# Kernel tuning notes

Hardware: AMD Instinct MI355X
Metric: run time of the kernel (lower is better)

## Reference

```python
import jax, jax.numpy as jnp
from jax import lax
import numpy as np

D_MODEL = 1024
BATCH = 32
SEQ = 2048
DEPTH = 1
DEC_BATCH = 4
DEC_SEQ = 8192

F32 = jnp.float32
RMS_EPS = 1e-6
N_MEM = 256
MLA_HEADS = 8
MLA_NOPE = 64
MLA_ROPE = 32
MLA_QK = MLA_NOPE + MLA_ROPE
MLA_V = 64
Q_LORA = 384
KV_LORA = 256
ROPE_THETA = 10000.0
Q_BLOCK = 128
RW_HEADS = 8
RW_HEAD = 64
RW_DIM = RW_HEADS * RW_HEAD
DECAY_LORA = 64
AAA_LORA = 64
GATE_LORA = 128
RW_COLS = 3 * RW_DIM + 2 * DECAY_LORA + 2 * AAA_LORA + GATE_LORA
LNX_EPS = 64e-5
X_HEADS = 4
X_HEAD = 128
X_DIM = X_HEADS * X_HEAD
N_BRANCH = 3
MLA_COLS = Q_LORA + KV_LORA + MLA_ROPE
IN_COLS = MLA_COLS + RW_COLS + X_DIM + N_BRANCH * D_MODEL
D_FF = 2816


def rms_norm(x, g, eps=RMS_EPS):
    xf = x.astype(F32)
    y = xf * lax.rsqrt(jnp.mean(xf * xf, axis=-1, keepdims=True) + eps)
    return (y * g.astype(F32)).astype(x.dtype)


def shift_prev(x):
    return jnp.pad(x, ((0, 0), (1, 0), (0, 0)))[:, :-1]


def shift_next(x):
    return jnp.pad(x, ((0, 0), (0, 1), (0, 0)))[:, 1:]


def rope(x, T):
    half = MLA_ROPE // 2
    inv = jnp.power(ROPE_THETA, -jnp.arange(half, dtype=F32) / half)
    ang = jnp.arange(T, dtype=F32)[:, None] * inv[None, :]
    cos = jnp.cos(ang)[None, :, None, :]
    sin = jnp.sin(ang)[None, :, None, :]
    x1 = x[..., :half].astype(F32)
    x2 = x[..., half:].astype(F32)
    return jnp.concatenate([x1 * cos - x2 * sin, x2 * cos + x1 * sin], axis=-1).astype(x.dtype)


def blocked_attention(q, k, v, scale):
    B, T, H, Dq = q.shape
    nb = T // Q_BLOCK
    qb = jnp.moveaxis(q.reshape(B, nb, Q_BLOCK, H, Dq), 1, 0)

    def one(qblk):
        s = jnp.einsum('bqhd,bkhd->bhqk', qblk, k).astype(F32) * scale
        p = jax.nn.softmax(s, axis=-1)
        return jnp.einsum('bhqk,bkhd->bqhd', p.astype(v.dtype), v)

    o = lax.map(one, qb)
    return jnp.moveaxis(o, 0, 1).reshape(B, T, H, v.shape[-1])


def wkv7_scan(r, decay, k, v, kk, b, reverse):
    B, T, H, N = r.shape
    xs = tuple(jnp.moveaxis(a, 1, 0) for a in (r, decay, k, v, kk, b))

    def step(S, inp):
        r_t, w_t, k_t, v_t, kk_t, b_t = inp
        sa = jnp.einsum('bhvk,bhk->bhv', S, kk_t)
        S = S * w_t[:, :, None, :] - sa[..., None] * b_t[:, :, None, :] + v_t[..., None] * k_t[:, :, None, :]
        y = jnp.einsum('bhvk,bhk->bhv', S, r_t)
        return S, y

    S0 = jnp.zeros((B, H, N, N), F32)
    _, ys = lax.scan(step, S0, xs, reverse=reverse)
    return jnp.moveaxis(ys, 0, 1)


def rwkv7_direction(r, k, v, kk, wl, al, w0, w2, a0, a2, k_a, r_k, reverse):
    B, T, _ = r.shape
    hs = lambda t: t.reshape(B, T, RW_HEADS, RW_HEAD)
    w = -jax.nn.softplus(-(w0.astype(F32) + jnp.tanh(wl) @ w2.astype(F32))) - 0.5
    decay = jnp.exp(-jnp.exp(w))
    a = jax.nn.sigmoid(a0.astype(F32) + al @ a2.astype(F32))
    kd = k * (1.0 + (a - 1.0) * k_a.astype(F32))
    rh, kdh, vh = hs(r), hs(kd), hs(v)
    y = wkv7_scan(rh, hs(decay), kdh, vh, kk, kk * hs(a), reverse)
    bonus = jnp.sum(rh * kdh * r_k.astype(F32), axis=-1, keepdims=True) * vh
    return y + bonus


def encoder_layer(x, mem, p, l):
    B, T, _ = x.shape
    h = rms_norm(x, p['norm_mix_g'][l])
    proj = h @ p['w_in'][l]
    idx = [int(i) for i in np.cumsum([Q_LORA, KV_LORA, MLA_ROPE, RW_COLS, X_DIM])]
    c_q, c_kv, k_r, rw, xq, gate_logits = jnp.split(proj, idx, axis=-1)

    H = MLA_HEADS
    q = (rms_norm(c_q, p['q_norm_g'][l]) @ p['w_uq'][l]).reshape(B, T, H, MLA_QK)
    kv = (rms_norm(c_kv, p['kv_norm_g'][l]) @ p['w_ukv'][l]).reshape(B, T, H, MLA_NOPE + MLA_V)
    k_nope, v_a = kv[..., :MLA_NOPE], kv[..., MLA_NOPE:]
    k = jnp.concatenate([k_nope, jnp.broadcast_to(k_r[:, :, None, :], (B, T, H, MLA_ROPE))], axis=-1)
    q = rms_norm(q, p['mla_qn_g'][l])
    k = rms_norm(k, p['mla_kn_g'][l])
    q = jnp.concatenate([q[..., :MLA_NOPE], rope(q[..., MLA_NOPE:], T)], axis=-1)
    k = jnp.concatenate([k[..., :MLA_NOPE], rope(k[..., MLA_NOPE:], T)], axis=-1)
    o_a = blocked_attention(q, k, v_a, MLA_QK ** -0.5).reshape(B, T, H * MLA_V) @ p['w_o_a'][l]

    rwf = rw.astype(F32)
    rwf = rwf + p['mu_prev'][l].astype(F32) * (shift_prev(rwf) - rwf) + p['mu_next'][l].astype(F32) * (shift_next(rwf) - rwf)
    idx2 = [int(i) for i in np.cumsum([RW_DIM, RW_DIM, RW_DIM, DECAY_LORA, DECAY_LORA, AAA_LORA, AAA_LORA])]
    r7, k7, v7, wl_f, wl_b, al_f, al_b, gl = jnp.split(rwf, idx2, axis=-1)
    kk = (k7 * p['k_k'][l].astype(F32)).reshape(B, T, RW_HEADS, RW_HEAD)
    kk = kk / jnp.maximum(jnp.sqrt(jnp.sum(kk * kk, axis=-1, keepdims=True)), 1e-12)
    y_f = rwkv7_direction(r7, k7, v7, kk, wl_f, al_f, p['w0_f'][l], p['w2_f'][l], p['a0_f'][l], p['a2_f'][l], p['k_a'][l], p['r_k'][l], False)
    y_b = rwkv7_direction(r7, k7, v7, kk, wl_b, al_b, p['w0_b'][l], p['w2_b'][l], p['a0_b'][l], p['a2_b'][l], p['k_a'][l], p['r_k'][l], True)
    y7 = y_f + y_b
    mu = jnp.mean(y7, axis=-1, keepdims=True)
    var = jnp.mean(jnp.square(y7 - mu), axis=-1, keepdims=True)
    y7 = ((y7 - mu) * lax.rsqrt(var + LNX_EPS)).reshape(B, T, RW_DIM)
    y7 = y7 * p['lnx_g'][l].astype(F32) + p['lnx_b'][l].astype(F32)
    g7 = jax.nn.sigmoid(gl) @ p['g2'][l].astype(F32)
    o_b = (y7 * g7).astype(x.dtype) @ p['w_o_b'][l]

    m = rms_norm(mem, p['mem_norm_g'][l])
    mkv = (m @ p['w_mkv'][l]).reshape(B, N_MEM, X_HEADS, 2 * X_HEAD)
    mk, mv = mkv[..., :X_HEAD], mkv[..., X_HEAD:]
    xqh = rms_norm(xq.reshape(B, T, X_HEADS, X_HEAD), p['x_qn_g'][l])
    mk = rms_norm(mk, p['x_kn_g'][l])
    s = jnp.einsum('bqhd,bkhd->bhqk', xqh, mk).astype(F32) * (X_HEAD ** -0.5)
    pr = jax.nn.softmax(s, axis=-1)
    o_c = jnp.einsum('bhqk,bkhd->bqhd', pr.astype(mv.dtype), mv).reshape(B, T, X_DIM) @ p['w_o_c'][l]

    gates = jax.nn.sigmoid(gate_logits.astype(F32)).reshape(B, T, N_BRANCH, D_MODEL).astype(x.dtype)
    merged = gates[:, :, 0] * o_a + gates[:, :, 1] * o_b + gates[:, :, 2] * o_c
    x = x + merged @ p['w_out'][l]

    h2 = rms_norm(x, p['norm_ffn_g'][l])
    up = h2 @ p['w_up'][l]
    u_gate, u_val = up[..., :D_FF], up[..., D_FF:]
    cw = p['conv_w'][l]
    c = cw[0] * shift_prev(u_gate) + cw[1] * u_gate + cw[2] * shift_next(u_gate) + p['conv_b'][l]
    act = jax.nn.gelu(c, approximate=False) * u_val
    return x + act @ p['w_down'][l]


def setup_inputs(seed: int = 0) -> dict:
    key = jax.random.key(seed)
    ks = iter(jax.random.split(key, 64))

    def nrm(shape, scale):
        return jax.random.normal(next(ks), shape, F32) * scale

    def gain(shape):
        return 1.0 + nrm(shape, 0.1)

    L = DEPTH
    return {
        'x_prompt': nrm((BATCH, SEQ, D_MODEL), 1.0),
        'x_sample': nrm((DEC_BATCH, DEC_SEQ, D_MODEL), 1.0),
        'mem_prompt': nrm((BATCH, N_MEM, D_MODEL), 1.0),
        'mem_sample': nrm((DEC_BATCH, N_MEM, D_MODEL), 1.0),
        'norm_mix_g': gain((L, D_MODEL)),
        'w_in': nrm((L, D_MODEL, IN_COLS), D_MODEL ** -0.5),
        'q_norm_g': gain((L, Q_LORA)),
        'w_uq': nrm((L, Q_LORA, MLA_HEADS * MLA_QK), Q_LORA ** -0.5),
        'kv_norm_g': gain((L, KV_LORA)),
        'w_ukv': nrm((L, KV_LORA, MLA_HEADS * (MLA_NOPE + MLA_V)), KV_LORA ** -0.5),
        'mla_qn_g': gain((L, MLA_QK)),
        'mla_kn_g': gain((L, MLA_QK)),
        'w_o_a': nrm((L, MLA_HEADS * MLA_V, D_MODEL), (MLA_HEADS * MLA_V) ** -0.5),
        'mu_prev': 0.3 + nrm((L, RW_COLS), 0.1),
        'mu_next': 0.3 + nrm((L, RW_COLS), 0.1),
        'w0_f': -2.0 + nrm((L, RW_DIM), 1.0),
        'w2_f': nrm((L, DECAY_LORA, RW_DIM), 0.5 * DECAY_LORA ** -0.5),
        'a0_f': nrm((L, RW_DIM), 0.1),
        'a2_f': nrm((L, AAA_LORA, RW_DIM), 0.5 * AAA_LORA ** -0.5),
        'w0_b': -2.0 + nrm((L, RW_DIM), 1.0),
        'w2_b': nrm((L, DECAY_LORA, RW_DIM), 0.5 * DECAY_LORA ** -0.5),
        'a0_b': nrm((L, RW_DIM), 0.1),
        'a2_b': nrm((L, AAA_LORA, RW_DIM), 0.5 * AAA_LORA ** -0.5),
        'g2': nrm((L, GATE_LORA, RW_DIM), GATE_LORA ** -0.5),
        'k_k': 0.85 + nrm((L, RW_DIM), 0.05),
        'k_a': 1.0 + nrm((L, RW_DIM), 0.1),
        'r_k': nrm((L, RW_HEADS, RW_HEAD), 0.1),
        'lnx_g': gain((L, RW_DIM)),
        'lnx_b': nrm((L, RW_DIM), 0.02),
        'w_o_b': nrm((L, RW_DIM, D_MODEL), RW_DIM ** -0.5),
        'mem_norm_g': gain((L, D_MODEL)),
        'w_mkv': nrm((L, D_MODEL, 2 * X_DIM), D_MODEL ** -0.5),
        'x_qn_g': gain((L, X_HEAD)),
        'x_kn_g': gain((L, X_HEAD)),
        'w_o_c': nrm((L, X_DIM, D_MODEL), X_DIM ** -0.5),
        'w_out': nrm((L, D_MODEL, D_MODEL), D_MODEL ** -0.5),
        'norm_ffn_g': gain((L, D_MODEL)),
        'w_up': nrm((L, D_MODEL, 2 * D_FF), D_MODEL ** -0.5),
        'conv_w': nrm((L, 3, D_FF), 3 ** -0.5),
        'conv_b': nrm((L, D_FF), 0.02),
        'w_down': nrm((L, D_FF, D_MODEL), D_FF ** -0.5),
    }


def reference(x_prompt, x_sample, mem_prompt, mem_sample, norm_mix_g, w_in, q_norm_g, w_uq, kv_norm_g, w_ukv,
              mla_qn_g, mla_kn_g, w_o_a, mu_prev, mu_next, w0_f, w2_f, a0_f, a2_f, w0_b, w2_b, a0_b, a2_b,
              g2, k_k, k_a, r_k, lnx_g, lnx_b, w_o_b, mem_norm_g, w_mkv, x_qn_g, x_kn_g, w_o_c, w_out,
              norm_ffn_g, w_up, conv_w, conv_b, w_down):
    p = dict(norm_mix_g=norm_mix_g, w_in=w_in, q_norm_g=q_norm_g, w_uq=w_uq, kv_norm_g=kv_norm_g, w_ukv=w_ukv,
             mla_qn_g=mla_qn_g, mla_kn_g=mla_kn_g, w_o_a=w_o_a, mu_prev=mu_prev, mu_next=mu_next,
             w0_f=w0_f, w2_f=w2_f, a0_f=a0_f, a2_f=a2_f, w0_b=w0_b, w2_b=w2_b, a0_b=a0_b, a2_b=a2_b,
             g2=g2, k_k=k_k, k_a=k_a, r_k=r_k, lnx_g=lnx_g, lnx_b=lnx_b, w_o_b=w_o_b,
             mem_norm_g=mem_norm_g, w_mkv=w_mkv, x_qn_g=x_qn_g, x_kn_g=x_kn_g, w_o_c=w_o_c, w_out=w_out,
             norm_ffn_g=norm_ffn_g, w_up=w_up, conv_w=conv_w, conv_b=conv_b, w_down=w_down)
    y_prompt = x_prompt
    y_sample = x_sample
    for l in range(DEPTH):
        y_prompt = encoder_layer(y_prompt, mem_prompt, p, l)
        y_sample = encoder_layer(y_sample, mem_sample, p, l)
    return (y_prompt, y_sample)
```

## Files before the change

### kernel.hip

```cpp
#include <hip/hip_runtime.h>
#include <hip/hip_cooperative_groups.h>
#include <cstdio>
#include <cstdint>
namespace cg = cooperative_groups;

typedef unsigned short u16;
typedef __attribute__((ext_vector_type(8))) short bf16x8;
typedef __attribute__((ext_vector_type(16))) float f32x16;

#ifndef MEGA
#define MEGA 1
#endif

constexpr int NT = 98304;
constexpr int NTP = 65536;
constexpr int NMEMROWS = 9216;
constexpr int NTHREADS = 256;
constexpr int LDS_BYTES = 73728;

constexpr size_t OFF_CTL = 0;
constexpr size_t OFF_WIN = 4096;
constexpr size_t OFF_WUQ = OFF_WIN + (size_t)6272 * 1024 * 2;
constexpr size_t OFF_WUKV = OFF_WUQ + (size_t)768 * 384 * 2;
constexpr size_t OFF_WOA = OFF_WUKV + (size_t)1024 * 256 * 2;
// ... 111 lines not shown
}

template <bool SINGLE = false, bool DEEP = true>
__device__ __forceinline__ void gemm_main(Acc& acc, u16* lds, const u16* pa0, const u16* pa1, const u16* pa2,
                                          const u16* pa3, const u16* pb0, const u16* pb1, const u16* pb2,
                                          const u16* pb3, int K) {
  const int tid = threadIdx.x;
  const int lr = tid >> 3, lk = (tid & 7) * 8;
  uint4 xa0, xa1, xa2, xa3, xb0, xb1, xb2, xb3;
  uint4 ya0, ya1, ya2, ya3, yb0, yb1, yb2, yb3;
  const int nk = K >> 6;
#define GLOAD(S, k0)                                                                         \
  S##a0 = *(const uint4*)(pa0 + (k0) + lk); S##a1 = *(const uint4*)(pa1 + (k0) + lk);         \
  S##a2 = *(const uint4*)(pa2 + (k0) + lk); S##a3 = *(const uint4*)(pa3 + (k0) + lk);         \
  S##b0 = *(const uint4*)(pb0 + (k0) + lk); S##b1 = *(const uint4*)(pb1 + (k0) + lk);         \
  S##b2 = *(const uint4*)(pb2 + (k0) + lk); S##b3 = *(const uint4*)(pb3 + (k0) + lk);
#define SSTORE(S, b)                                                                         \
  {                                                                                          \
    u16* A_ = lds + (b) * (2 * LTILE) + lr * LROW + lk;                                      \
    u16* B_ = A_ + LTILE;                                                                    \
    *(uint4*)(A_) = S##a0; *(uint4*)(A_ + 32 * LROW) = S##a1;                                \
    *(uint4*)(A_ + 64 * LROW) = S##a2; *(uint4*)(A_ + 96 * LROW) = S##a3;                    \
    *(uint4*)(B_) = S##b0; *(uint4*)(B_ + 32 * LROW) = S##b1;                                \
    *(uint4*)(B_ + 64 * LROW) = S##b2; *(uint4*)(B_ + 96 * LROW) = S##b3;                    \
  }
  if (!DEEP) {
    GLOAD(x, 0)
    SSTORE(x, 0)
    __syncthreads();
    for (int kt = 0; kt < nk; kt++) {
      if (kt + 1 < nk) { GLOAD(x, (kt + 1) * 64) }
      gemm_compute(acc, lds, SINGLE ? 0 : (kt & 1));
      if (SINGLE) __syncthreads();
      if (kt + 1 < nk) { SSTORE(x, SINGLE ? 0 : ((kt + 1) & 1)) }
      __syncthreads();
    }
    return;
  }
  GLOAD(x, 0)
  GLOAD(y, 64)
  SSTORE(x, 0)
  __syncthreads();
  for (int kt = 0; kt < nk; kt += 2) {
    if (kt + 2 < nk) { GLOAD(x, (kt + 2) * 64) }
    __builtin_amdgcn_sched_barrier(0);
    gemm_compute(acc, lds, 0);
    if (SINGLE) __syncthreads();
    SSTORE(y, SINGLE ? 0 : 1)
    __syncthreads();
    if (kt + 3 < nk) { GLOAD(y, (kt + 3) * 64) }
    __builtin_amdgcn_sched_barrier(0);
    gemm_compute(acc, lds, SINGLE ? 0 : 1);
    if (SINGLE) __syncthreads();
    if (kt + 2 < nk) { SSTORE(x, 0) }
    __syncthreads();
  }
#undef GLOAD
#undef SSTORE
}

template <bool SINGLE = false, bool DEEP = true>
__device__ __forceinline__ void gemm_lin(Acc& acc, u16* lds, const u16* A, long lda, const u16* B, long ldb, int K) {
  const int lr = threadIdx.x >> 3;
  gemm_main<SINGLE, DEEP>(acc, lds, A + (long)lr * lda, A + (long)(lr + 32) * lda, A + (long)(lr + 64) * lda,
            A + (long)(lr + 96) * lda, B + (long)lr * ldb, B + (long)(lr + 32) * ldb, B + (long)(lr + 64) * ldb,
            B + (long)(lr + 96) * ldb, K);
}

template <class F>
__device__ __forceinline__ void epi_each(const Acc& acc, F f) {
  const int lane = threadIdx.x & 63, wave = threadIdx.x >> 6, wm = wave >> 1, wn = wave & 1;
#pragma unroll
  for (int i = 0; i < 2; i++)
#pragma unroll
    for (int j = 0; j < 2; j++)
#pragma unroll
      for (int g = 0; g < 4; g++) {
        int r0 = 64 * wm + 32 * i + 8 * g + 4 * (lane >> 5);
        int c = 64 * wn + 32 * j + (lane & 31);
        f(r0, c, acc.a[i][j][4 * g + 0], acc.a[i][j][4 * g + 1], acc.a[i][j][4 * g + 2], acc.a[i][j][4 * g + 3]);
      }
}

__device__ __forceinline__ bool tile_map(int k, int MT, int NTL, int& mt, int& nt) {
  const int G = gridDim.x;
  if (G & 7) {
    int it = blockIdx.x + k * G;
    if (it >= MT * NTL) return false;
    mt = it / NTL; nt = it % NTL;
    return true;
  }
  const int xcd = blockIdx.x & 7, lb = blockIdx.x >> 3, nbx = G >> 3;
  const int mtx0 = (MT * xcd) >> 3, mtx1 = (MT * (xcd + 1)) >> 3, MTX = mtx1 - mtx0;
  const int idx = lb + k * nbx;
  if (idx >= MTX * NTL) return false;
  const int mg0 = idx / (8 * NTL);
  const int base = mg0 * 8;
  const int gsz = (MTX - base) < 8 ? (MTX - base) : 8;
  const int rem = idx - mg0 * 8 * NTL;
  nt = rem / gsz;
  mt = mtx0 + base + rem % gsz;
  return true;
}

template <class NMap, class KMap>
__device__ __forceinline__ void cvtw(const float* __restrict__ W, int srcN, u16* __restrict__ Wt, int dN, int dK,
                     const float* __restrict__ gain, NMap nmap, KMap kmap, long gtid, long gsz) {
  const int kch = dK >> 3;
  const long total = (long)dN * kch;
  for (long i = gtid; i < total; i += gsz) {
    int n = (int)(i % dN), kc = (int)(i / dN);
    int sn = nmap(n);
    float v[8];
#pragma unroll
    for (int j = 0; j < 8; j++) {
      int sk = kmap(kc * 8 + j);
      float x = 0.f;
      if (sn >= 0 && sk >= 0) {
        x = W[(long)sk * srcN + sn];
        if (gain) x *= gain[sk];
      }
      v[j] = x;
    }
    uint4 o;
    o.x = pack2(v[0], v[1]); o.y = pack2(v[2], v[3]); o.z = pack2(v[4], v[5]); o.w = pack2(v[6], v[7]);
    *(uint4*)(Wt + (long)n * dK + kc * 8) = o;
  }
}

__device__ __forceinline__ void phase0(const Params& P) {
  const long gtid = (long)blockIdx.x * NTHREADS + threadIdx.x, gsz = (long)gridDim.x * NTHREADS;
  unsigned char* ws = P.ws;
  if (gtid == 0) { ((unsigned*)(ws + OFF_CTL))[0] = 0u; }
  auto idn = [](int n) { return n; };
  cvtw(P.in[5], 6176, (u16*)(ws + OFF_WIN), 6272, 1024, P.in[4],
       [](int n) {
         if (n < 640) return n;
         if (n < 2560) return 672 + (n - 640);
         if (n < 3072) return 2592 + (n - 2560);
         if (n < 3104) return 640 + (n - 3072);
         if (n < 3200) return -1;
         return 3104 + (n - 3200);
       },
       idn, gtid, gsz);
  cvtw(P.in[7], 768, (u16*)(ws + OFF_WUQ), 768, 384, P.in[6], idn, idn, gtid, gsz);
  cvtw(P.in[9], 1024, (u16*)(ws + OFF_WUKV), 1024, 256, P.in[8], idn, idn, gtid, gsz);
  cvtw(P.in[12], 1024, (u16*)(ws + OFF_WOA), 1024, 768, nullptr, idn,
       [](int k) { int h = k / 96, d = k % 96; return d < 64 ? h * 64 + d : -1; }, gtid, gsz);
  cvtw(P.in[29], 1024, (u16*)(ws + OFF_WOB), 1024, 512, nullptr, idn, idn, gtid, gsz);
  cvtw(P.in[34], 1024, (u16*)(ws + OFF_WOC), 1024, 512, nullptr, idn, idn, gtid, gsz);
  cvtw(P.in[31], 1024, (u16*)(ws + OFF_WMKV), 1024, 1024, P.in[30], idn, idn, gtid, gsz);
  cvtw(P.in[35], 1024, (u16*)(ws + OFF_WOUT), 1024, 1024, nullptr, idn, idn, gtid, gsz);
  cvtw(P.in[37], 5632, (u16*)(ws + OFF_WUP), 5632, 1024, P.in[36],
       [](int n) { int t = n >> 7, w = n & 127; return w < 64 ? t * 64 + w : 2816 + t * 64 + (w - 64); }, idn, gtid, gsz);
  cvtw(P.in[40], 1024, (u16*)(ws + OFF_WDOWN), 1024, 2816, nullptr, idn, idn, gtid, gsz);
  cvtw(P.in[23], 512, (u16*)(ws + OFF_G2), 512, 128, nullptr, idn, idn, gtid, gsz);
  cvtw(P.in[16], 512, (u16*)(ws + OFF_W2F), 512, 64, nullptr, idn, idn, gtid, gsz);
  cvtw(P.in[20], 512, (u16*)(ws + OFF_W2B), 512, 64, nullptr, idn, idn, gtid, gsz);
  cvtw(P.in[18], 512, (u16*)(ws + OFF_A2F), 512, 64, nullptr, idn, idn, gtid, gsz);
  cvtw(P.in[22], 512, (u16*)(ws + OFF_A2B), 512, 64, nullptr, idn, idn, gtid, gsz);
}

__device__ __forceinline__ void norm_row(const float* __restrict__ src, u16* __restrict__ dst) {
  const int lane = threadIdx.x & 63;
  float4 v0 = *(const float4*)(src + lane * 4);
  float4 v1 = *(const float4*)(src + 256 + lane * 4);
  float4 v2 = *(const float4*)(src + 512 + lane * 4);
  float4 v3 = *(const float4*)(src + 768 + lane * 4);
  float ss = v0.x * v0.x + v0.y * v0.y + v0.z * v0.z + v0.w * v0.w + v1.x * v1.x + v1.y * v1.y + v1.z * v1.z +
             v1.w * v1.w + v2.x * v2.x + v2.y * v2.y + v2.z * v2.z + v2.w * v2.w + v3.x * v3.x + v3.y * v3.y +
             v3.z * v3.z + v3.w * v3.w;
  ss = wave_sum(ss);
  float r = rsqrtf(ss * (1.f / 1024.f) + 1e-6f);
  uint2 o;
  o.x = pack2(v0.x * r, v0.y * r); o.y = pack2(v0.z * r, v0.w * r); *(uint2*)(dst + lane * 4) = o;
  o.x = pack2(v1.x * r, v1.y * r); o.y = pack2(v1.z * r, v1.w * r); *(uint2*)(dst + 256 + lane * 4) = o;
  o.x = pack2(v2.x * r, v2.y * r); o.y = pack2(v2.z * r, v2.w * r); *(uint2*)(dst + 512 + lane * 4) = o;
  o.x = pack2(v3.x * r, v3.y * r); o.y = pack2(v3.z * r, v3.w * r); *(uint2*)(dst + 768 + lane * 4) = o;
}

__device__ __forceinline__ void phase0b(const Params& P) {
  const int wave = threadIdx.x >> 6;
  u16* H = (u16*)(P.ws + OFF_H);
  u16* MH = (u16*)(P.ws + OFF_MH);
  for (int row = blockIdx.x * 4 + wave; row < NT + NMEMROWS; row += gridDim.x * 4) {
    if (row < NT) {
      const float* src = row < NTP ? P.in[0] + (size_t)row * 1024 : P.in[1] + (size_t)(row - NTP) * 1024;
      norm_row(src, H + (size_t)row * 1024);
    } else {
      int mr = row - NT;
      const float* src = mr < 8192 ? P.in[2] + (size_t)mr * 1024 : P.in[3] + (size_t)(mr - 8192) * 1024;
      norm_row(src, MH + (size_t)mr * 1024);
    }
  }
}

__device__ __forceinline__ void phase1(const Params& P, u16* lds) {
  unsigned char* ws = P.ws;
  const u16* H = (const u16*)(ws + OFF_H);
  const u16* Win = (const u16*)(ws + OFF_WIN);
  u16* CQKV = (u16*)(ws + OFF_CQKV);
  u16* RW = (u16*)(ws + OFF_RW);
  u16* XQ = (u16*)(ws + OFF_XQ);
  for (int kk_ = 0;; kk_++) {
    int mt, nt;
    if (!tile_map(kk_, 768, 25, mt, nt)) break;
    Acc acc; acc_zero(acc);
    {
      int m0 = mt * 128, n0 = nt * 128;
      gemm_lin(acc, lds, H + (size_t)m0 * 1024, 1024, Win + (size_t)n0 * 1024, 1024, 1024);
      epi_each(acc, [&](int r0, int c, float v0, float v1, float v2, float v3) {
        int n = n0 + c;
        u16* dst; int ld;
        if (n < 640) { dst = CQKV + n; ld = 672; }
        else if (n < 2560) { dst = RW + (n - 640); ld = 1920; }
        else if (n < 3072) { dst = XQ + (n - 2560); ld = 512; }
        else if (n < 3104) { dst = CQKV + 640 + (n - 3072); ld = 672; }
        else return;
        size_t row = (size_t)(m0 + r0);
        dst[row * ld] = f2bf(v0); dst[(row + 1) * ld] = f2bf(v1); dst[(row + 2) * ld] = f2bf(v2); dst[(row + 3) * ld] = f2bf(v3);
      });
    }
  }
  for (int i2 = blockIdx.x; i2 < 72 * 8; i2 += gridDim.x) {
    Acc acc; acc_zero(acc);
    {
      int mt = i2 / 8, nt = i2 % 8;
      int m0 = mt * 128, n0 = nt * 128;
      gemm_lin(acc, lds, (const u16*)(ws + OFF_MH) + (size_t)m0 * 1024, 1024, (const u16*)(ws + OFF_WMKV) + (size_t)n0 * 1024, 1024, 1024);
      u16* MKV = (u16*)(ws + OFF_MKV);
      epi_each(acc, [&](int r0, int c, float v0, float v1, float v2, float v3) {
        u16* dst = MKV + (size_t)(m0 + r0) * 1024 + n0 + c;
        dst[0] = f2bf(v0); dst[1024] = f2bf(v1); dst[2048] = f2bf(v2); dst[3072] = f2bf(v3);
      });
    }
  }
}

__device__ __forceinline__ void phase2(const Params& P, u16* lds) {
  unsigned char* ws = P.ws;
  const u16* CQKV = (const u16*)(ws + OFF_CQKV);
  u16* Q = (u16*)((unsigned char*)P.out + DO_Q);
  u16* Kb = (u16*)((unsigned char*)P.out + DO_K);
  u16* Vt = (u16*)((unsigned char*)P.out + DO_VT);
  __shared__ float rstd_s[128];
  const int tid = threadIdx.x;
  for (int it = blockIdx.x; it < 768 * 14; it += gridDim.x) {
    int mt = it / 14, nt = it % 14;
    int m0 = mt * 128;
    const bool isq = nt < 6;
    {
      int r = tid >> 1, hf = tid & 1;
      const u16* src = CQKV + (size_t)(m0 + r) * 672 + (isq ? hf * 192 : 384 + hf * 128);
      int nch = isq ? 24 : 16;
      float ss = 0.f;
      for (int c = 0; c < nch; c++) {
        uint4 u = *(const uint4*)(src + c * 8);
        float a;
        a = bflo(u.x); ss += a * a; a = bfhi(u.x); ss += a * a;
        a = bflo(u.y); ss += a * a; a = bfhi(u.y); ss += a * a;
        a = bflo(u.z); ss += a * a; a = bfhi(u.z); ss += a * a;
        a = bflo(u.w); ss += a * a; a = bfhi(u.w); ss += a * a;
      }
      ss += dppf<0xB1>(ss);
      if (hf == 0) rstd_s[r] = rsqrtf(ss / (isq ? 384.f : 256.f) + 1e-6f);
    }
    __syncthreads();
    Acc acc; acc_zero(acc);
    if (isq) {
      int n0 = nt * 128;
      gemm_lin(acc, lds, CQKV + (size_t)m0 * 672, 672, (const u16*)(ws + OFF_WUQ) + (size_t)n0 * 384, 384, 384);
      epi_each(acc, [&](int r0, int c, float v0, float v1, float v2, float v3) {
        u16* dst = Q + (size_t)(m0 + r0) * 768 + n0 + c;
        dst[0] = f2bf(v0 * rstd_s[r0]); dst[768] = f2bf(v1 * rstd_s[r0 + 1]);
        dst[1536] = f2bf(v2 * rstd_s[r0 + 2]); dst[2304] = f2bf(v3 * rstd_s[r0 + 3]);
      });
    } else {
      int head = nt - 6;
      int n0 = head * 128;
      gemm_lin(acc, lds, CQKV + (size_t)m0 * 672 + 384, 672, (const u16*)(ws + OFF_WUKV) + (size_t)n0 * 256, 256, 256);
      int seq, start, T;
      tok_seq(m0, seq, start, T);
      u16* vtb = Vt + vt_base(seq) + (size_t)head * 64 * T + (m0 - start);
      epi_each(acc, [&](int r0, int c, float v0, float v1, float v2, float v3) {
        v0 *= rstd_s[r0]; v1 *= rstd_s[r0 + 1]; v2 *= rstd_s[r0 + 2]; v3 *= rstd_s[r0 + 3];
        if (c < 64) {
          u16* dst = Kb + (size_t)(m0 + r0) * 768 + head * 96 + c;
          dst[0] = f2bf(v0); dst[768] = f2bf(v1); dst[1536] = f2bf(v2); dst[2304] = f2bf(v3);
        } else {
          uint2 o; o.x = pack2(v0, v1); o.y = pack2(v2, v3);
          *(uint2*)(vtb + (size_t)(c - 64) * T + r0) = o;
        }
      });
    }
    __syncthreads();
  }
}

__device__ __forceinline__ void phase3(const Params& P) {
  unsigned char* ws = P.ws;
  const u16* CQKV = (const u16*)(ws + OFF_CQKV);
  u16* Kb = (u16*)((unsigned char*)P.out + DO_K);
  const float* gk = P.in[11];
  const int tid = threadIdx.x;
  const int sub = tid >> 4, i = tid & 15;
  const float inv = powf(10000.f, -(float)i / 16.f);
  const float g0 = gk[4 * i], g1 = gk[4 * i + 1], g2 = gk[4 * i + 2], g3 = gk[4 * i + 3], gr1 = gk[64 + i], gr2 = gk[80 + i];
  for (long pr = (long)blockIdx.x * 16 + sub; pr < (long)NT * 8; pr += (long)gridDim.x * 16) {
    int tok = (int)(pr >> 3), head = (int)(pr & 7);
    u16* kp = Kb + (size_t)tok * 768 + head * 96;
    uint2 u = *(const uint2*)(kp + 4 * i);
    float a0 = bflo(u.x), a1 = bfhi(u.x), a2 = bflo(u.y), a3 = bfhi(u.y);
    float x1 = bf2f(CQKV[(size_t)tok * 672 + 640 + i]);
    float x2 = bf2f(CQKV[(size_t)tok * 672 + 656 + i]);
    float ss = a0 * a0 + a1 * a1 + a2 * a2 + a3 * a3 + x1 * x1 + x2 * x2;
    ss = sum16(ss);
    float r = rsqrtf(ss * (1.f / 96.f) + 1e-6f);
    int seq, start, T;
    tok_seq(tok, seq, start, T);
    float ang = (float)(tok - start) * inv;
    float sn, cs;
    sincosf(ang, &sn, &cs);
    x1 *= r * gr1; x2 *= r * gr2;
    uint2 o; o.x = pack2(a0 * r * g0, a1 * r * g1); o.y = pack2(a2 * r * g2, a3 * r * g3);
    *(uint2*)(kp + 4 * i) = o;
    kp[64 + i] = f2bf(x1 * cs - x2 * sn);
    kp[80 + i] = f2bf(x2 * cs + x1 * sn);
  }
  const u16* MKV = (const u16*)(ws + OFF_MKV);
  u16* MK = (u16*)(ws + OFF_MK);
  u16* MVT = (u16*)(ws + OFF_MVT);
  const float* gxk = P.in[33];
  for (int pr = blockIdx.x * 16 + sub; pr < NMEMROWS * 4; pr += gridDim.x * 16) {
    int row = pr >> 2, head = pr & 3;
    int b = row >> 8, key = row & 255;
    uint4 u = *(const uint4*)(MKV + (size_t)row * 1024 + head * 256 + 8 * i);
    float a0 = bflo(u.x), a1 = bfhi(u.x), a2 = bflo(u.y), a3 = bfhi(u.y), a4 = bflo(u.z), a5 = bfhi(u.z), a6 = bflo(u.w), a7 = bfhi(u.w);
    float ss = a0 * a0 + a1 * a1 + a2 * a2 + a3 * a3 + a4 * a4 + a5 * a5 + a6 * a6 + a7 * a7;
    ss = sum16(ss);
    float r = rsqrtf(ss * (1.f / 128.f) + 1e-6f);
    const float* g = gxk + 8 * i;
    uint4 o;
    o.x = pack2(a0 * r * g[0], a1 * r * g[1]); o.y = pack2(a2 * r * g[2], a3 * r * g[3]);
    o.z = pack2(a4 * r * g[4], a5 * r * g[5]); o.w = pack2(a6 * r * g[6], a7 * r * g[7]);
    *(uint4*)(MK + ((size_t)(b * 4 + head) * 256 + key) * 128 + 8 * i) = o;
  }
  for (long e = (long)blockIdx.x * NTHREADS + tid; e < (long)NMEMROWS * 512; e += (long)gridDim.x * NTHREADS) {
    int row = (int)(e >> 9), c = (int)(e & 511);
    int head = c >> 7, dv = c & 127;
    int b = row >> 8, key = row & 255;
    MVT[((size_t)(b * 4 + head) * 128 + dv) * 256 + key] = MKV[(size_t)row * 1024 + head * 256 + 128 + dv];
  }
}

template <int DQK, int DV, bool ROPE, bool PREF>
__device__ __forceinline__ void attn_item(u16* lds, const u16* Qp, long qld, const u16* Kp, long kld, const u16* Vtp, long vld,
                          int nkeys, const float* __restrict__ gq, float qscale, int tpos0, u16* Op, long old) {
  constexpr int KP = DQK + 8;
// ... 318 lines not shown
        L[SC_KD + o] = kdv[j];
      }
      br = sum8(br); kr = sum8(kr); bon = sum8(bon);
      if ((tid & 7) == 0) { L[SC_BR + pt] = br; L[SC_CKR + pt] = kr + bon; }
    }
    __syncthreads();
    if (ch + 1 < nch) SLOAD(ch + 1)
    {
#pragma unroll 1
      for (int qo = 0; qo < 4; qo++) {
        f32x2 yk = (f32x2){0.f, 0.f};
#pragma unroll
        for (int qi = 0; qi < 8; qi++) {
          const int q = qo * 8 + qi;
          const int tt = dir ? 31 - q : q;
          const float* ob = L + tt * 64 + 8 * seg;
          float4 kka = *(const float4*)(ob + SC_KK), kkb = *(const float4*)(ob + SC_KK + 4);
          float4 wra = *(const float4*)(ob + SC_WR), wrb = *(const float4*)(ob + SC_WR + 4);
          float4 wda = *(const float4*)(ob + SC_WD), wdb = *(const float4*)(ob + SC_WD + 4);
          float4 bba = *(const float4*)(ob + SC_BB), bbb = *(const float4*)(ob + SC_BB + 4);
          float4 kda = *(const float4*)(ob + SC_KD), kdb = *(const float4*)(ob + SC_KD + 4);
          float br = L[SC_BR + tt], ckr = L[SC_CKR + tt];
          float kk[8] = {kka.x, kka.y, kka.z, kka.w, kkb.x, kkb.y, kkb.z, kkb.w};
          float wr[8] = {wra.x, wra.y, wra.z, wra.w, wrb.x, wrb.y, wrb.z, wrb.w};
          float wd[8] = {wda.x, wda.y, wda.z, wda.w, wdb.x, wdb.y, wdb.z, wdb.w};
          float bb[8] = {bba.x, bba.y, bba.z, bba.w, bbb.x, bbb.y, bbb.z, bbb.w};
          float kd[8] = {kda.x, kda.y, kda.z, kda.w, kdb.x, kdb.y, kdb.z, kdb.w};
          if (NRG == 1) {
            float2 vv = *(const float2*)(L + SC_V + tt * 64 + 2 * rp);
            f32x2 v2 = (f32x2){vv.x, vv.y};
            f32x2 p1 = st[0] * kk[0], p2 = st[0] * wr[0];
#pragma unroll
            for (int k = 1; k < 8; k++) { p1 += st[k] * kk[k]; p2 += st[k] * wr[k]; }
            p1.x = sum8(p1.x); p1.y = sum8(p1.y); p2.x = sum8(p2.x); p2.y = sum8(p2.y);
            f32x2 y2 = p2 - p1 * br + v2 * ckr;
            if (qi == seg) yk = y2;
#pragma unroll
            for (int k = 0; k < 8; k++) st[k] = st[k] * wd[k] - p1 * bb[k] + v2 * kd[k];
          } else {
            const float v = L[SC_V + tt * 64 + 32 * rg + rp];
            f32x2 q1 = st[0] * (f32x2){kk[0], kk[1]}, q2 = st[0] * (f32x2){wr[0], wr[1]};
#pragma unroll
            for (int i = 1; i < 4; i++) {
              q1 += st[i] * (f32x2){kk[2 * i], kk[2 * i + 1]};
              q2 += st[i] * (f32x2){wr[2 * i], wr[2 * i + 1]};
            }
            const float p1 = sum8(q1.x + q1.y), p2 = sum8(q2.x + q2.y);
            const float y = p2 - p1 * br + v * ckr;
            if (qi == seg) yk.x = y;
#pragma unroll
            for (int i = 0; i < 4; i++)
              st[i] = st[i] * (f32x2){wd[2 * i], wd[2 * i + 1]} - p1 * (f32x2){bb[2 * i], bb[2 * i + 1]} + v * (f32x2){kd[2 * i], kd[2 * i + 1]};
          }
        }
        {
          const int q = qo * 8 + seg;
          const int tt = dir ? 31 - q : q;
          if (NRG == 1) *(float2*)(L + SC_Y + tt * 64 + 2 * rp) = make_float2(yk.x, yk.y);
          else L[SC_Y + tt * 64 + 32 * rg + rp] = yk.x;
        }
      }
    }
    __syncthreads();
    if (NRG == 1 || (pc >> 5) == rg) {
      const float* yp = L + SC_Y + pt * 64 + pc;
      uint4 u;
      u.x = pack2(yp[0], yp[1]); u.y = pack2(yp[2], yp[3]); u.z = pack2(yp[4], yp[5]); u.w = pack2(yp[6], yp[7]);
      *(uint4*)(Y + (size_t)(start + t0 + pt) * 512 + hc + pc) = u;
    }
  }
#undef SLOAD
}

__device__ __forceinline__ void phase4(const Params& P, unsigned char* ldsb) {
  __shared__ int s_item;
  unsigned* ctr = (unsigned*)(P.ws + OFF_CTL);
  u16* lds = (u16*)ldsb;
  u16* Q = (u16*)((unsigned char*)P.out + DO_Q);
  const u16* Kb = (const u16*)((unsigned char*)P.out + DO_K);
  const u16* Vt = (const u16*)((unsigned char*)P.out + DO_VT);
  u16* XQ = (u16*)(P.ws + OFF_XQ);
  const u16* MK = (const u16*)(P.ws + OFF_MK);
  const u16* MVT = (const u16*)(P.ws + OFF_MVT);
  const int total = 128 + 512 * 13;
  const float LOG2E = 1.4426950408889634f;
  while (true) {
    __syncthreads();
    if (threadIdx.x == 0) s_item = (int)atomicAdd(ctr, 1u);
    __syncthreads();
    const int q = s_item;
    if (q >= total) break;
    int kind, idx;
    if (q < 128) { kind = 0; idx = q; }
    else if (q < 640) { kind = 1; idx = q - 128; }
    else if (q < 640 + 2048) { kind = 2; idx = q - 640; }
    else { kind = 3; idx = q - 2688; }
    if (kind == 0) {
      int rg = idx & 1, dir = (idx >> 1) & 1, head = (idx >> 2) & 7, sl = idx >> 5;
      scan_item<2>(P, ldsb, 32 + sl, head, dir, rg);
    } else if (kind == 1) {
      int dir = idx & 1, head = (idx >> 1) & 7, sl = idx >> 4;
      scan_item<1>(P, ldsb, sl, head, dir, 0);
    } else if (kind <= 3) {
      int seq, head, qb, T, start;
      if (kind == 2) { seq = 32 + (idx >> 9); head = (idx >> 6) & 7; qb = idx & 63; T = 8192; start = NTP + (seq - 32) * 8192; }
      else { seq = idx >> 7; head = (idx >> 4) & 7; qb = idx & 15; T = 2048; start = seq * 2048; }
      const size_t tok0 = (size_t)start + qb * 128;
      attn_item<96, 64, true, true>(lds, Q + tok0 * 768 + head * 96, 768, Kb + (size_t)start * 768 + head * 96, 768,
                              Vt + vt_base(seq) + (size_t)head * 64 * T, T, T, P.in[10],
                              0.10206207261596577f * LOG2E, qb * 128, Q + tok0 * 768 + head * 96, 768);
    }
  }
#ifdef SCANREP
  __syncthreads();
  for (int idx = blockIdx.x; idx < 576; idx += gridDim.x) {
    int dir = idx & 1, head = (idx >> 1) & 7, sl = idx >> 4;
    __syncthreads();
    scan_item<1>(P, ldsb, sl, head, dir, 0);
  }
#endif
  __syncthreads();
  for (int idx = blockIdx.x; idx < 3072; idx += gridDim.x) {
    int mt = idx >> 2, head = idx & 3;
    int seq, start, T;
    tok_seq(mt * 128, seq, start, T);
    const size_t tok0 = (size_t)mt * 128;
    attn_item<128, 128, false, false>(lds, XQ + tok0 * 512 + head * 128, 512, MK + (size_t)(seq * 4 + head) * 256 * 128, 128,
                                      MVT + (size_t)(seq * 4 + head) * 128 * 256, 256, 256, P.in[32],
                                      0.08838834764831845f * LOG2E, 0, XQ + tok0 * 512 + head * 128, 512);
  }
}

__device__ __forceinline__ void phase5(const Params& P, u16* lds) {
  __shared__ float st_mean[256], st_rstd[256];
  unsigned char* ws = P.ws;
  const u16* RW = (const u16*)(ws + OFF_RW);
  const u16* YF = (const u16*)(ws + OFF_YF);
  u16* YB = (u16*)(ws + OFF_YB);
  const u16* G2 = (const u16*)(ws + OFF_G2);
  const float* mup = P.in[13] + 1792;
  const float* mun = P.in[14] + 1792;
  const float* lng = P.in[27];
  const float* lnb = P.in[28];
  const int tid = threadIdx.x;
  for (int it = blockIdx.x; it < 768 * 4; it += gridDim.x) {
    int mt = it >> 2, nt = it & 3;
    int m0 = mt * 128, n0 = nt * 128;
    int seq, start, T;
    tok_seq(m0, seq, start, T);
    {
      int r = tid >> 1, hh = tid & 1;
      const u16* pf = YF + (size_t)(m0 + r) * 512 + n0 + hh * 64;
      const u16* pb = YB + (size_t)(m0 + r) * 512 + n0 + hh * 64;
      float sm = 0.f, sq = 0.f;
      for (int c = 0; c < 8; c++) {
        uint4 a = *(const uint4*)(pf + 8 * c), b = *(const uint4*)(pb + 8 * c);
        float y;
        y = bflo(a.x) + bflo(b.x); sm += y; sq += y * y; y = bfhi(a.x) + bfhi(b.x); sm += y; sq += y * y;
        y = bflo(a.y) + bflo(b.y); sm += y; sq += y * y; y = bfhi(a.y) + bfhi(b.y); sm += y; sq += y * y;
        y = bflo(a.z) + bflo(b.z); sm += y; sq += y * y; y = bfhi(a.z) + bfhi(b.z); sm += y; sq += y * y;
        y = bflo(a.w) + bflo(b.w); sm += y; sq += y * y; y = bfhi(a.w) + bfhi(b.w); sm += y; sq += y * y;
      }
      float mean = sm * (1.f / 64.f);
      float var = fmaxf(sq * (1.f / 64.f) - mean * mean, 0.f);
      st_mean[tid] = mean;
      st_rstd[tid] = rsqrtf(var + 64e-5f);
    }
    {
      const int lr = tid >> 3, lk = (tid & 7) * 8;
#pragma unroll
      for (int kb = 0; kb < 2; kb++) {
#pragma unroll
        for (int i = 0; i < 4; i++) {
          int r = lr + 32 * i;
          int t = m0 + r - start;
          float v[8];
          mix8(RW + (size_t)(m0 + r) * 1920 + 1792 + kb * 64 + lk, t > 0, t < T - 1, mup + kb * 64 + lk, mun + kb * 64 + lk, v);
          uint4 u;
          u.x = pack2(sigmoidf_(v[0]), sigmoidf_(v[1])); u.y = pack2(sigmoidf_(v[2]), sigmoidf_(v[3]));
          u.z = pack2(sigmoidf_(v[4]), sigmoidf_(v[5])); u.w = pack2(sigmoidf_(v[6]), sigmoidf_(v[7]));
          *(uint4*)(lds + kb * (2 * LTILE) + r * LROW + lk) = u;
          *(uint4*)(lds + kb * (2 * LTILE) + LTILE + r * LROW + lk) = *(const uint4*)(G2 + (size_t)(n0 + r) * 128 + kb * 64 + lk);
        }
      }
    }
    __syncthreads();
    Acc acc; acc_zero(acc);
    gemm_compute(acc, lds, 0);
    gemm_compute(acc, lds, 1);
    epi_each(acc, [&](int r0, int c, float v0, float v1, float v2, float v3) {
      int hh = c >> 6;
      float g = lng[n0 + c], b = lnb[n0 + c];
      float vv[4] = {v0, v1, v2, v3};
#pragma unroll
      for (int k = 0; k < 4; k++) {
        size_t o = (size_t)(m0 + r0 + k) * 512 + n0 + c;
        float y = bf2f(YF[o]) + bf2f(YB[o]);
        int si = (r0 + k) * 2 + hh;
        float yn = (y - st_mean[si]) * st_rstd[si] * g + b;
        YB[o] = f2bf(yn * vv[k]);
      }
    });
    __syncthreads();
  }
}

__device__ __forceinline__ void merge_branch(Acc& mg, u16* lds, const u16* Hrow, const u16* Wg_rows, const u16* Abr,
                                             const u16* Wbr, int Kb) {
  unsigned* G = (unsigned*)(lds + 2 * LTILE);
  {
    Acc acc; acc_zero(acc);
    gemm_lin<false, false>(acc, lds, Hrow, 1024, Wg_rows, 1024, 1024);
#pragma unroll
    for (int i = 0; i < 2; i++)
#pragma unroll
      for (int j = 0; j < 2; j++)
#pragma unroll
        for (int r = 0; r < 8; r++)
          G[((i * 2 + j) * 8 + r) * 256 + threadIdx.x] = pack2(sigmoidf_(acc.a[i][j][2 * r]), sigmoidf_(acc.a[i][j][2 * r + 1]));
  }
  Acc acc; acc_zero(acc);
  gemm_lin<true, false>(acc, lds, Abr, Kb, Wbr, Kb, Kb);
#pragma unroll
  for (int i = 0; i < 2; i++)
#pragma unroll
    for (int j = 0; j < 2; j++)
#pragma unroll
      for (int r = 0; r < 8; r++) {
        unsigned g = G[((i * 2 + j) * 8 + r) * 256 + threadIdx.x];
        mg.a[i][j][2 * r] += bflo(g) * acc.a[i][j][2 * r];
        mg.a[i][j][2 * r + 1] += bfhi(g) * acc.a[i][j][2 * r + 1];
      }
  __syncthreads();
}
__device__ __forceinline__ void phase6(const Params& P, u16* lds) {
  unsigned char* ws = P.ws;
  const u16* H = (const u16*)(ws + OFF_H);
  const u16* Wg = (const u16*)(ws + OFF_WIN) + (size_t)3200 * 1024;
  u16* MG = (u16*)(ws + OFF_MERGED);
  const u16* A0 = (const u16*)((unsigned char*)P.out + DO_Q);
  const u16* A1 = (const u16*)(ws + OFF_YB);
  const u16* A2 = (const u16*)(ws + OFF_XQ);
  const u16* W0 = (const u16*)(ws + OFF_WOA);
  const u16* W1 = (const u16*)(ws + OFF_WOB);
  const u16* W2 = (const u16*)(ws + OFF_WOC);
  for (int kk_ = 0;; kk_++) {
    int mt, nt;
    if (!tile_map(kk_, 768, 8, mt, nt)) break;
    int m0 = mt * 128, n0 = nt * 128;
    Acc mg; acc_zero(mg);
    const u16* Hrow = H + (size_t)m0 * 1024;
#pragma nounroll
    for (int br = 0; br < 3; br++) {
      const u16* Ab = br == 0 ? A0 + (size_t)m0 * 768 : (br == 1 ? A1 + (size_t)m0 * 512 : A2 + (size_t)m0 * 512);
      const u16* Wb = br == 0 ? W0 + (size_t)n0 * 768 : (br == 1 ? W1 + (size_t)n0 * 512 : W2 + (size_t)n0 * 512);
      merge_branch(mg, lds, Hrow, Wg + (size_t)(br * 1024 + n0) * 1024, Ab, Wb, br == 0 ? 768 : 512);
    }
    epi_each(mg, [&](int r0, int c, float v0, float v1, float v2, float v3) {
      u16* dst = MG + (size_t)(m0 + r0) * 1024 + n0 + c;
      dst[0] = f2bf(v0); dst[1024] = f2bf(v1); dst[2048] = f2bf(v2); dst[3072] = f2bf(v3);
    });
  }
}

__device__ __forceinline__ void phase7(const Params& P, u16* lds) {
  unsigned char* ws = P.ws;
  const u16* MG = (const u16*)(ws + OFF_MERGED);
  const u16* W = (const u16*)(ws + OFF_WOUT);
  for (int kk_ = 0;; kk_++) {
    int mt, nt;
    if (!tile_map(kk_, 768, 8, mt, nt)) break;
    int m0 = mt * 128, n0 = nt * 128;
    Acc acc; acc_zero(acc);
    gemm_lin(acc, lds, MG + (size_t)m0 * 1024, 1024, W + (size_t)n0 * 1024, 1024, 1024);
    const float* xin = m0 < NTP ? P.in[0] + (size_t)m0 * 1024 : P.in[1] + (size_t)(m0 - NTP) * 1024;
    float* xo = P.out + (size_t)m0 * 1024;
    epi_each(acc, [&](int r0, int c, float v0, float v1, float v2, float v3) {
      size_t o = (size_t)r0 * 1024 + n0 + c;
      xo[o] = xin[o] + v0; xo[o + 1024] = xin[o + 1024] + v1; xo[o + 2048] = xin[o + 2048] + v2; xo[o + 3072] = xin[o + 3072] + v3;
    });
  }
}

__device__ __forceinline__ void phase8(const Params& P) {
  const int wave = threadIdx.x >> 6;
  u16* H = (u16*)(P.ws + OFF_H);
  for (int row = blockIdx.x * 4 + wave; row < NT; row += gridDim.x * 4)
    norm_row(P.out + (size_t)row * 1024, H + (size_t)row * 1024);
}

__device__ __forceinline__ float erf_as(float x) {
  const float ax = fabsf(x);
  const float t = __builtin_amdgcn_rcpf(1.f + 0.3275911f * ax);
  const float y = ((((1.061405429f * t - 1.453152027f) * t + 1.421413741f) * t - 0.284496736f) * t + 0.254829592f) * t;
  const float r = 1.f - y * __builtin_amdgcn_exp2f(-ax * ax * 1.4426950408889634f);
  return copysignf(r, x);
}
__device__ __forceinline__ void phase9(const Params& P, u16* lds) {
  unsigned char* ws = P.ws;
  const u16* H = (const u16*)(ws + OFF_H);
  const u16* W = (const u16*)(ws + OFF_WUP);
  u16* ACT = (u16*)(ws + OFF_ACT);
  const float* cw = P.in[38];
  const float* cb = P.in[39];
  float* Lf = (float*)lds;
  const int tid = threadIdx.x, lane = tid & 63, wave = tid >> 6, wm = wave >> 1, wn = wave & 1;
  for (int kk_ = 0;; kk_++) {
    int mt, nt;
    if (!tile_map(kk_, 808, 44, mt, nt)) break;
    int start, T, ti;
    if (mt < 544) { int s = mt / 17; ti = mt % 17; start = s * 2048; T = 2048; }
    else { int m2 = mt - 544; int s = m2 / 66; ti = m2 % 66; start = NTP + s * 8192; T = 8192; }
    const int p0 = 126 * ti - 1;
    const int lr = tid >> 3;
    const u16* pa[4];
#pragma unroll
    for (int i = 0; i < 4; i++) {
      int p = p0 + lr + 32 * i;
      p = p < 0 ? 0 : (p > T - 1 ? T - 1 : p);
      pa[i] = H + (size_t)(start + p) * 1024;
    }
    const u16* Bt = W + (size_t)nt * 128 * 1024;
    Acc acc; acc_zero(acc);
    gemm_main(acc, lds, pa[0], pa[1], pa[2], pa[3], Bt + (size_t)lr * 1024, Bt + (size_t)(lr + 32) * 1024,
              Bt + (size_t)(lr + 64) * 1024, Bt + (size_t)(lr + 96) * 1024, 1024);
    {
      float* dst = Lf + wn * 8192;
#pragma unroll
      for (int i = 0; i < 2; i++)
#pragma unroll
        for (int j = 0; j < 2; j++)
#pragma unroll
          for (int r = 0; r < 16; r++) {
            int rr = 64 * wm + 32 * i + (r & 3) + 8 * (r >> 2) + 4 * (lane >> 5);
            dst[rr * 64 + 32 * j + (lane & 31)] = acc.a[i][j][r];
          }
    }
    __syncthreads();
    {
      const int c = tid & 63, rgp = tid >> 6;
      const int col = nt * 64 + c;
      const float w0 = cw[col], w1 = cw[2816 + col], w2 = cw[2 * 2816 + col], bb = cb[col];
      int rbeg = rgp * 32; if (rbeg < 1) rbeg = 1;
// ... 99 lines not shown
```

Baseline: 11.50 ms.

## Pack GEMM epilogue stores into bf16 pairs and flatten scan scheduling

Adds a helper that uses a DPP lane swap so that adjacent even/odd lanes each write a packed 32-bit pair of bf16 values instead of four scattered 16-bit stores. It is applied to the input-projection, Q up-projection and merge-gate epilogues. Separately, the long-sequence RWKV scan items are no longer split two ways by row-group (scan_item<2>); they now run as single items (scan_item<1>) in the same queue as the short-sequence scans. The aim is fewer, wider global stores, at the cost of a cross-lane shuffle and lower parallelism on the long scans.

```diff
diff --git a/kernel.hip b/kernel.hip
--- a/kernel.hip
+++ b/kernel.hip
@@ -217,6 +217,19 @@
       }
 }
 
+__device__ __forceinline__ void store_bf16_pairs(u16* colbase, long ld, int c, float v0, float v1, float v2, float v3) {
+  const bool odd = c & 1;
+  const float sA = odd ? v0 : v2, sB = odd ? v1 : v3;
+  const float rA = dppf<0xB1>(sA), rB = dppf<0xB1>(sB);
+  if (!odd) {
+    *(unsigned*)(colbase) = pack2(v0, rA);
+    *(unsigned*)(colbase + ld) = pack2(v1, rB);
+  } else {
+    *(unsigned*)(colbase + 2 * ld - 1) = pack2(rA, v2);
+    *(unsigned*)(colbase + 3 * ld - 1) = pack2(rB, v3);
+  }
+}
+
 __device__ __forceinline__ bool tile_map(int k, int MT, int NTL, int& mt, int& nt) {
   const int G = gridDim.x;
   if (G & 7) {
@@ -352,8 +365,7 @@
         else if (n < 3072) { dst = XQ + (n - 2560); ld = 512; }
         else if (n < 3104) { dst = CQKV + 640 + (n - 3072); ld = 672; }
         else return;
-        size_t row = (size_t)(m0 + r0);
-        dst[row * ld] = f2bf(v0); dst[(row + 1) * ld] = f2bf(v1); dst[(row + 2) * ld] = f2bf(v2); dst[(row + 3) * ld] = f2bf(v3);
+        store_bf16_pairs(dst + (size_t)(m0 + r0) * ld, ld, c, v0, v1, v2, v3);
       });
     }
   }
@@ -406,9 +418,8 @@
       int n0 = nt * 128;
       gemm_lin(acc, lds, CQKV + (size_t)m0 * 672, 672, (const u16*)(ws + OFF_WUQ) + (size_t)n0 * 384, 384, 384);
       epi_each(acc, [&](int r0, int c, float v0, float v1, float v2, float v3) {
-        u16* dst = Q + (size_t)(m0 + r0) * 768 + n0 + c;
-        dst[0] = f2bf(v0 * rstd_s[r0]); dst[768] = f2bf(v1 * rstd_s[r0 + 1]);
-        dst[1536] = f2bf(v2 * rstd_s[r0 + 2]); dst[2304] = f2bf(v3 * rstd_s[r0 + 3]);
+        store_bf16_pairs(Q + (size_t)(m0 + r0) * 768 + n0 + c, 768, c, v0 * rstd_s[r0], v1 * rstd_s[r0 + 1],
+                         v2 * rstd_s[r0 + 2], v3 * rstd_s[r0 + 3]);
       });
     } else {
       int head = nt - 6;
@@ -893,7 +904,7 @@
   u16* XQ = (u16*)(P.ws + OFF_XQ);
   const u16* MK = (const u16*)(P.ws + OFF_MK);
   const u16* MVT = (const u16*)(P.ws + OFF_MVT);
-  const int total = 128 + 512 * 13;
+  const int total = 576 + 6144;
   const float LOG2E = 1.4426950408889634f;
   while (true) {
     __syncthreads();
@@ -902,16 +913,13 @@
     const int q = s_item;
     if (q >= total) break;
     int kind, idx;
-    if (q < 128) { kind = 0; idx = q; }
-    else if (q < 640) { kind = 1; idx = q - 128; }
-    else if (q < 640 + 2048) { kind = 2; idx = q - 640; }
-    else { kind = 3; idx = q - 2688; }
-    if (kind == 0) {
-      int rg = idx & 1, dir = (idx >> 1) & 1, head = (idx >> 2) & 7, sl = idx >> 5;
-      scan_item<2>(P, ldsb, 32 + sl, head, dir, rg);
-    } else if (kind == 1) {
-      int dir = idx & 1, head = (idx >> 1) & 7, sl = idx >> 4;
-      scan_item<1>(P, ldsb, sl, head, dir, 0);
+    if (q < 576) { kind = 1; idx = q; }
+    else if (q < 576 + 2048) { kind = 2; idx = q - 576; }
+    else { kind = 3; idx = q - 2624; }
+    if (kind == 1) {
+      int i2 = idx < 64 ? idx : idx - 64;
+      int dir = i2 & 1, head = (i2 >> 1) & 7, sl = i2 >> 4;
+      scan_item<1>(P, ldsb, idx < 64 ? 32 + sl : sl, head, dir, 0);
     } else if (kind <= 3) {
       int seq, head, qb, T, start;
       if (kind == 2) { seq = 32 + (idx >> 9); head = (idx >> 6) & 7; qb = idx & 63; T = 8192; start = NTP + (seq - 32) * 8192; }
@@ -1068,8 +1076,7 @@
       merge_branch(mg, lds, Hrow, Wg + (size_t)(br * 1024 + n0) * 1024, Ab, Wb, br == 0 ? 768 : 512);
     }
     epi_each(mg, [&](int r0, int c, float v0, float v1, float v2, float v3) {
-      u16* dst = MG + (size_t)(m0 + r0) * 1024 + n0 + c;
-      dst[0] = f2bf(v0); dst[1024] = f2bf(v1); dst[2048] = f2bf(v2); dst[3072] = f2bf(v3);
+      store_bf16_pairs(MG + (size_t)(m0 + r0) * 1024 + n0 + c, 1024, c, v0, v1, v2, v3);
     });
   }
 }
```

Measured after the change: 11.35 ms. Within noise of the previous version (-1.3%).
